# Optimization experiments

Hardware: AMD Instinct MI355X
Metric: run time of the kernel (lower is better)

The kernel has to match this reference:

```python
import numpy as np
import jax
import jax.numpy as jnp
from jax import lax

D_MODEL = 1024
BATCH = 8
SEQ = 2048
DEPTH = 2

CTX_LEN = 256
GRID_W = 64
MIX_DIM = D_MODEL
HEAD_DIM = 64
NA_DIM = MIX_DIM // 2
NA_HEADS = NA_DIM // HEAD_DIM
NA_WIN_ROWS = 8
NA_WIN_COLS = 16
POOL_DIM = MIX_DIM // 4
POOL_WINDOWS = (2, 4, 8, 16)
POOL_GROUPS = len(POOL_WINDOWS)
POOL_GROUP_DIM = POOL_DIM // POOL_GROUPS
ML_DIM = MIX_DIM // 4
ML_HEADS = ML_DIM // HEAD_DIM
ML_CHUNK = 64
ML_CONV_W = 5
ML_N_GATES = 4 * ML_HEADS
IN_COLS = 3 * NA_DIM + POOL_DIM + 4 * ML_DIM + ML_N_GATES
PEER_KEYS = 128
PEER_EXPERTS = PEER_KEYS * PEER_KEYS
PEER_HEADS = 8
PEER_TOPK = 16
PEER_DKEY = 256
PEER_BLOCK = 128
ROPE_BASE = 10000.0
EPS = 1e-6


def _rms(x, g):
    xf = x.astype(jnp.float32)
    y = xf * lax.rsqrt(jnp.mean(xf * xf, axis=-1, keepdims=True) + EPS)
    return (y * g.astype(jnp.float32)).astype(x.dtype)


def _heads(u, n_heads):
    return u.reshape(u.shape[:-1] + (n_heads, HEAD_DIM))


def _split_cols(p):
    sizes = (NA_DIM, NA_DIM, NA_DIM, POOL_DIM, ML_DIM, ML_DIM, ML_DIM, ML_DIM, ML_N_GATES)
    offs = np.cumsum(sizes)[:-1].tolist()
    return jnp.split(p, offs, axis=-1)


def _na_latent(q, k, v, k_ctx, v_ctx, rpb):
    B, S, H, d = q.shape
    R = S // GRID_W
    KR = min(NA_WIN_ROWS, R)
    qg = q.reshape(B, R, GRID_W, H, d)
    kg = k.reshape(B, R, GRID_W, H, d)
    vg = v.reshape(B, R, GRID_W, H, d)
    r = jnp.arange(R)
    r0 = jnp.clip(r - KR // 2, 0, R - KR)
    rows = r0[:, None] + jnp.arange(KR)[None, :]
    k_strip = kg[:, rows]
    v_strip = vg[:, rows]
    cq = jnp.arange(GRID_W)
    c0 = jnp.clip(cq - NA_WIN_COLS // 2, 0, GRID_W - NA_WIN_COLS)
    in_win = (cq[None, :] >= c0[:, None]) & (cq[None, :] < c0[:, None] + NA_WIN_COLS)
    br = rows - r[:, None] + (NA_WIN_ROWS - 1)
    bc = jnp.clip(cq[None, :] - cq[:, None] + (NA_WIN_COLS - 1), 0, 2 * NA_WIN_COLS - 2)
    bias = rpb[:, br[:, None, :, None], bc[None, :, None, :]]
    bias = jnp.transpose(bias, (1, 0, 2, 3, 4)).astype(jnp.float32)
    scale = HEAD_DIM ** -0.5
    s_win = jnp.einsum('brwhd,brkxhd->brhwkx', qg, k_strip).astype(jnp.float32) * scale + bias
    s_win = jnp.where(in_win[:, None, :], s_win, -jnp.inf).reshape(B, R, H, GRID_W, KR * GRID_W)
    s_ctx = jnp.einsum('brwhd,bchd->brhwc', qg, k_ctx).astype(jnp.float32) * scale
    p = jax.nn.softmax(jnp.concatenate([s_win, s_ctx], axis=-1), axis=-1).astype(v.dtype)
    p_win = p[..., :KR * GRID_W].reshape(B, R, H, GRID_W, KR, GRID_W)
    p_ctx = p[..., KR * GRID_W:]
    o = jnp.einsum('brhwkx,brkxhd->brwhd', p_win, v_strip) + jnp.einsum('brhwc,bchd->brwhd', p_ctx, v_ctx)
    return o.reshape(B, S, H * d)


def _na_context(q, k, v):
    s = jnp.einsum('bqhd,bkhd->bhqk', q, k).astype(jnp.float32) * HEAD_DIM ** -0.5
    p = jax.nn.softmax(s, axis=-1).astype(v.dtype)
    o = jnp.einsum('bhqk,bkhd->bqhd', p, v)
    return o.reshape(o.shape[:2] + (NA_DIM,))


def _pool_mix(u, pool_w, pool_scale):
    B, T, _ = u.shape
    ug = u.reshape(B, T, POOL_GROUPS, POOL_GROUP_DIM)
    csum = jnp.concatenate([jnp.zeros((B, 1, POOL_GROUPS, POOL_GROUP_DIM), jnp.float32),
                            jnp.cumsum(ug.astype(jnp.float32), axis=1)], axis=1)
    t = jnp.arange(T)
    outs = []
    for gi, w in enumerate(POOL_WINDOWS):
        lo = jnp.clip(t - w // 2, 0, T - 1)
        hi = jnp.clip(t + (w - w // 2 - 1), 0, T - 1)
        total = csum[:, hi + 1, gi] - csum[:, lo, gi]
        cnt = (hi - lo + 1).astype(jnp.float32)[None, :, None]
        outs.append(total / cnt)
    pooled = jnp.stack(outs, axis=2).astype(u.dtype) - ug
    mixed = jnp.einsum('btgc,gcd->btgd', pooled, pool_w)
    return mixed.reshape(B, T, POOL_DIM) * pool_scale


def _dwconv(u, w):
    C = u.shape[-1]
    return lax.conv_general_dilated(u, w[:, None, :].astype(u.dtype), window_strides=(1,), padding='SAME',
                                    dimension_numbers=('NWC', 'WIO', 'NWC'), feature_group_count=C)


def _axial_rope(T):
    t = jnp.arange(T)
    row = (t // GRID_W).astype(jnp.float32)
    col = (t % GRID_W).astype(jnp.float32)
    nf = HEAD_DIM // 4
    inv = ROPE_BASE ** (-jnp.arange(nf, dtype=jnp.float32) / nf)
    ang = jnp.stack([row[:, None] * inv, col[:, None] * inv], axis=1)
    return jnp.cos(ang), jnp.sin(ang)


def _apply_rope(x, cos, sin):
    xs = x.reshape(x.shape[:-1] + (2, 2, HEAD_DIM // 4))
    a, b = xs[..., 0, :], xs[..., 1, :]
    out = jnp.stack([a * cos - b * sin, a * sin + b * cos], axis=-2)
    return out.reshape(x.shape)


def _mlstm_inputs(uq, uk, uv, ug, conv_w, gate_b, rope):
    qk = jax.nn.silu(_dwconv(jnp.concatenate([uq, uk], axis=-1), conv_w))
    q, k = jnp.split(qk, 2, axis=-1)
    to_h = lambda u: jnp.moveaxis(_heads(u, ML_HEADS).astype(jnp.float32), 2, 1)
    q, k, v = to_h(q), to_h(k), to_h(uv)
    if rope is not None:
        q = _apply_rope(q, *rope)
        k = _apply_rope(k, *rope)
    k = k * HEAD_DIM ** -0.5
    g = ug.astype(jnp.float32) + gate_b.astype(jnp.float32)
    g = jnp.moveaxis(g.reshape(g.shape[:2] + (4, ML_HEADS)), (2, 3), (0, 2))
    gates = (g[0], jax.nn.log_sigmoid(g[1]), g[2], jax.nn.log_sigmoid(g[3]))
    return q, k, v, gates


def _mlstm_chunked(q, k, v, log_i, log_f, state):
    B, H, T, d = q.shape
    L = min(ML_CHUNK, T)
    nc = T // L

    def chunks(a):
        return jnp.moveaxis(a.reshape(a.shape[:2] + (nc, L) + a.shape[3:]), 2, 0)

    lower = jnp.tril(jnp.ones((L, L), dtype=bool))

    def step(carry, inp):
        C, n, m = carry
        qc, kc, vc, ic, fc = inp
        b = jnp.cumsum(fc, axis=-1)
        log_d = jnp.where(lower, b[..., :, None] - b[..., None, :] + ic[..., None, :], -jnp.inf)
        inter = b + m[..., None]
        m_t = jnp.maximum(inter, jnp.max(log_d, axis=-1))
        w_intra = jnp.einsum('bhtd,bhsd->bhts', qc, kc) * jnp.exp(log_d - m_t[..., None])
        w_inter = jnp.exp(inter - m_t)
        num = jnp.einsum('bhts,bhsd->bhtd', w_intra, vc) + w_inter[..., None] * jnp.einsum('bhtd,bhde->bhte', qc, C)
        den = jnp.sum(w_intra, axis=-1) + w_inter * jnp.einsum('bhtd,bhd->bht', qc, n)
        h = num / jnp.maximum(jnp.abs(den), jnp.exp(-m_t))[..., None]
        b_last = b[..., -1]
        log_w = b_last[..., None] - b + ic
        m_new = jnp.maximum(b_last + m, jnp.max(log_w, axis=-1))
        w_s = jnp.exp(log_w - m_new[..., None])
        decay = jnp.exp(b_last + m - m_new)
        C_new = decay[..., None, None] * C + jnp.einsum('bhs,bhsd,bhse->bhde', w_s, kc, vc)
        n_new = decay[..., None] * n + jnp.einsum('bhs,bhsd->bhd', w_s, kc)
        return (C_new, n_new, m_new), h

    state, h = lax.scan(step, state, (chunks(q), chunks(k), chunks(v), chunks(log_i), chunks(log_f)))
    return jnp.moveaxis(h, 0, 2).reshape(B, H, T, d), state


def _mlstm_out(h, uo, norm_g):
    hf = h * lax.rsqrt(jnp.mean(h * h, axis=-1, keepdims=True) + EPS)
    hf = jnp.moveaxis(hf, 1, 2).reshape(h.shape[0], h.shape[2], ML_DIM)
    return (hf * norm_g.astype(jnp.float32)).astype(uo.dtype) * jax.nn.sigmoid(uo)


def _token_mix(xn, hn, w_in, ml_gate_b, na_q_g, na_k_g, na_rpb, pool_w, pool_scale, ml_conv, ml_norm_g,
               need_ctx_out):
    lq, lk, lv, lpool, lmq, lmk, lmv, lmo, lmg = _split_cols(xn @ w_in)
    cq, ck, cv, cpool, cmq, cmk, cmv, cmo, cmg = _split_cols(hn @ w_in)
    qn = lambda u: _rms(_heads(u, NA_HEADS), na_q_g)
    kn = lambda u: _rms(_heads(u, NA_HEADS), na_k_g)
    k_ctx, v_ctx = kn(ck), _heads(cv, NA_HEADS)
    na_lat = _na_latent(qn(lq), kn(lk), _heads(lv, NA_HEADS), k_ctx, v_ctx, na_rpb)
    pool_lat = _pool_mix(lpool, pool_w, pool_scale)
    T = xn.shape[1]
    ql, kl, vl, gl = _mlstm_inputs(lmq, lmk, lmv, lmg, ml_conv, ml_gate_b, _axial_rope(T))
    qc, kc, vc, gc = _mlstm_inputs(cmq, cmk, cmv, cmg, ml_conv, ml_gate_b, None)
    B = xn.shape[0]
    zero = (jnp.zeros((B, ML_HEADS, HEAD_DIM, HEAD_DIM), jnp.float32),
            jnp.zeros((B, ML_HEADS, HEAD_DIM), jnp.float32),
            jnp.zeros((B, ML_HEADS), jnp.float32))
    fl = lambda a: jnp.flip(a, axis=2)
    h_cf, st_f = _mlstm_chunked(qc, kc, vc, gc[0], gc[1], zero)
    h_cb, st_b = _mlstm_chunked(fl(qc), fl(kc), fl(vc), fl(gc[2]), fl(gc[3]), zero)
    h_lf, _ = _mlstm_chunked(ql, kl, vl, gl[0], gl[1], st_f)
    h_lb, _ = _mlstm_chunked(fl(ql), fl(kl), fl(vl), fl(gl[2]), fl(gl[3]), st_b)
    ml_lat = _mlstm_out(h_lf + fl(h_lb), lmo, ml_norm_g)
    y_lat = jnp.concatenate([na_lat, pool_lat, ml_lat], axis=-1)
    if not need_ctx_out:
        return y_lat, None
    na_ctx = _na_context(qn(cq), k_ctx, v_ctx)
    pool_ctx = _pool_mix(cpool, pool_w, pool_scale)
    ml_ctx = _mlstm_out(h_cf + fl(h_cb), cmo, ml_norm_g)
    y_ctx = jnp.concatenate([na_ctx, pool_ctx, ml_ctx], axis=-1)
    return y_lat, y_ctx


def _peer(xn, wq, sub_keys, u_tab, v_tab):
    B, T, D = xn.shape
    n = B * T
    tok = xn.reshape(n, D)
    q = (tok @ wq).reshape(n, PEER_HEADS, 2, PEER_DKEY // 2).astype(jnp.float32)
    s = jnp.einsum('nhpd,hpkd->nhpk', q, sub_keys.astype(jnp.float32))
    s1, i1 = lax.top_k(s[:, :, 0], PEER_TOPK)
    s2, i2 = lax.top_k(s[:, :, 1], PEER_TOPK)
    cand_s = (s1[..., :, None] + s2[..., None, :]).reshape(n, PEER_HEADS, PEER_TOPK * PEER_TOPK)
    cand_i = (i1[..., :, None] * PEER_KEYS + i2[..., None, :]).reshape(n, PEER_HEADS, PEER_TOPK * PEER_TOPK)
    top_s, pos = lax.top_k(cand_s, PEER_TOPK)
    idx = jnp.take_along_axis(cand_i, pos, axis=-1)
    gate = jax.nn.softmax(top_s, axis=-1).astype(xn.dtype)
    nb = n // PEER_BLOCK

    def block(args):
        xb, ib, gb = args
        u_e = u_tab[ib]
        v_e = v_tab[ib]
        a = jax.nn.gelu(jnp.einsum('nd,nhkd->nhk', xb, u_e)) * gb
        return jnp.einsum('nhk,nhkd->nd', a, v_e)

    out = lax.map(block, (tok.reshape(nb, PEER_BLOCK, D),
# ... rest of the reference not shown
```

## Files before the change

kernel.hip:

```cpp
#include <hip/hip_runtime.h>
#include <hip/hip_cooperative_groups.h>
#include <cstdio>
namespace cg = cooperative_groups;

#ifndef MEGA
#define MEGA 1
#endif

typedef unsigned short u16;
typedef __attribute__((ext_vector_type(8))) short bf16x8;
typedef __attribute__((ext_vector_type(4))) float f32x4;

#define ML_ROWS 16384
#define MC_ROWS 2048
#define MT_ROWS 18432
#define INC 2832
#define INC_PAD 2944
#define SLOT 4480
#define SMEM_BYTES 69632
#define NPHASES 25

struct P {
  const float *x, *c, *ctx, *c_ctx, *w_ada, *b_ada, *norm1_g, *w_in, *ml_gate_b, *na_q_g, *na_k_g, *na_rpb,
      *pool_w, *pool_scale, *ml_conv, *ml_norm_g, *w_out, *norm2_g, *peer_wq, *peer_keys, *peer_u, *peer_v;
// ... 50 lines not shown
__device__ __forceinline__ float sigmoidf_(float x) { return 1.f / (1.f + __expf(-x)); }
__device__ __forceinline__ float siluf_(float x) { return x / (1.f + __expf(-x)); }

#define XB_TMO      128
#define XB_XCNT(j)  (256  + 64 * (j))
#define XB_XSUB(j)  (1280 + 64 * (j))
#define XB_XGEN(j)  (2304 + 64 * (j))
#define XB_TOP      3328
#define XB_TOPGEN   3392
#define XCD_BAR_WORDS 3456
#define XB_SPIN_CAP (1u << 18)
#define LAS __attribute__((address_space(3)))
__device__ __forceinline__ unsigned xb_ld(unsigned* p)              { return __hip_atomic_load(p, __ATOMIC_RELAXED, __HIP_MEMORY_SCOPE_AGENT); }
__device__ __forceinline__ unsigned xb_add(unsigned* p, unsigned v) { return __hip_atomic_fetch_add(p, v, __ATOMIC_RELAXED, __HIP_MEMORY_SCOPE_AGENT); }
__device__ __forceinline__ unsigned xb_xcc_id() { return (unsigned)__builtin_amdgcn_s_getreg((3 << 11) | 20) & 0xFu; }
#define XB_SPIN(cond, bar) do { unsigned _sp = 0; while (cond) { __builtin_amdgcn_s_sleep(1); \
    if ((++_sp & 255u) == 0u) { if (xb_ld(&(bar)[XB_TMO])) break; if (_sp > XB_SPIN_CAP) { atomicAdd(&(bar)[XB_TMO], 1u); break; } } } } while (0)
struct XcdBarrier { unsigned* bar; unsigned x; volatile LAS unsigned* st; };
__device__ __forceinline__ XcdBarrier xcd_barrier_post(unsigned* bar, volatile LAS unsigned* st) {
    XcdBarrier b; b.bar = bar; b.x = xb_xcc_id(); b.st = st;
    if (threadIdx.x == 0) (void)xb_add(&bar[XB_XCNT(b.x)], 1u);
    return b;
}
__device__ __forceinline__ void xcd_barrier_complete(unsigned* bar, unsigned x, unsigned& nloc, unsigned& nx) {
    const unsigned G = gridDim.x * gridDim.y * gridDim.z;
    unsigned sum, cnt, mine, sp = 0u;
    for (;;) {
        sum = 0u; cnt = 0u; mine = 0u;
#pragma unroll
        for (unsigned j = 0; j < 16; ++j) { const unsigned c = xb_ld(&bar[XB_XCNT(j)]); sum += c; cnt += (c > 0u) ? 1u : 0u; mine = (j == x) ? c : mine; }
        if (sum == G) break;
        __builtin_amdgcn_s_sleep(1);
        if ((++sp & 255u) == 0u) { if (xb_ld(&bar[XB_TMO])) break; if (sp > XB_SPIN_CAP) { atomicAdd(&bar[XB_TMO], 1u); break; } }
    }
    nloc = mine > 0u ? mine : 1u; nx = cnt > 0u ? cnt : 1u;
}
__device__ __forceinline__ void xcd_barrier(const XcdBarrier& b) {
    asm volatile("s_waitcnt vmcnt(0)" ::: "memory");
    __syncthreads();
    if (threadIdx.x == 0) {
        unsigned* bar = b.bar;
        __builtin_amdgcn_s_waitcnt(0);
        unsigned nloc = b.st[0], nx = b.st[1];
        if (nloc == 0u) { xcd_barrier_complete(bar, b.x, nloc, nx); b.st[0] = nloc; b.st[1] = nx; }
        const unsigned old = xb_add(&bar[XB_XSUB(b.x)], 1u);
        const unsigned gen = old / nloc;
        if (old + 1u == (gen + 1u) * nloc) {
            __builtin_amdgcn_fence(__ATOMIC_RELEASE, "agent");
            asm volatile("s_waitcnt vmcnt(0)" ::: "memory");
            const unsigned og = xb_add(&bar[XB_TOP], 1u);
            const unsigned tg = og / nx;
            if (og + 1u == (tg + 1u) * nx) xb_add(&bar[XB_TOPGEN], 1u);
            else XB_SPIN(xb_ld(&bar[XB_TOPGEN]) == tg, bar);
            __builtin_amdgcn_fence(__ATOMIC_ACQUIRE, "agent");
            xb_add(&bar[XB_XGEN(b.x)], 1u);
            asm volatile("s_waitcnt vmcnt(0)" ::: "memory");
        } else {
            XB_SPIN(xb_ld(&bar[XB_XGEN(b.x)]) == gen, bar);
            __builtin_amdgcn_fence(__ATOMIC_ACQUIRE, "agent");
            asm volatile("s_waitcnt vmcnt(0)" ::: "memory");
        }
    }
    __syncthreads();
}

__device__ __forceinline__ void transpose_item(const float* __restrict__ src, int N, u16* __restrict__ dst, int kt, int nt, float* tl) {
  const int tid = threadIdx.x;
#pragma unroll 4
  for (int i = 0; i < 16; i++) {
    int idx = tid + 256 * i;
    int kk = idx >> 6, nn = idx & 63;
    int n = nt * 64 + nn;
    float v = (n < N) ? src[(size_t)(kt * 64 + kk) * N + n] : 0.f;
    tl[kk * 65 + nn] = v;
  }
  __syncthreads();
#pragma unroll 4
  for (int i = 0; i < 16; i++) {
    int idx = tid + 256 * i;
    int nn = idx >> 6, kk = idx & 63;
    dst[(size_t)(nt * 64 + nn) * 1024 + kt * 64 + kk] = f2bf(tl[kk * 65 + nn]);
  }
  __syncthreads();
}

__device__ __forceinline__ void wst_item(const P& p, int it, float* sm) {
  const int tid = threadIdx.x;
  int l = it >> 8, hp = (it >> 4) & 15, dt = it & 15;
  float* As = sm;
  float* Ks = sm + 64 * 33;
  const float* wq = p.peer_wq + (size_t)l * 1024 * 2048;
  const float* keys = p.peer_keys + ((size_t)l * 16 + hp) * 128 * 128;
  int d = tid & 63, cg_ = tid >> 6;
  float acc[32];
#pragma unroll
  for (int c = 0; c < 32; c++) acc[c] = 0.f;
  for (int jc = 0; jc < 4; jc++) {
    __syncthreads();
#pragma unroll
    for (int i = 0; i < 8; i++) {
      int idx = tid + 256 * i;
      int dd = idx >> 5, j = idx & 31;
      As[dd * 33 + j] = wq[(size_t)(dt * 64 + dd) * 2048 + hp * 128 + jc * 32 + j];
    }
#pragma unroll
    for (int i = 0; i < 16; i++) {
      int idx = tid + 256 * i;
      int k = idx >> 5, j = idx & 31;
      Ks[k * 33 + j] = keys[k * 128 + jc * 32 + j];
    }
    __syncthreads();
    for (int j = 0; j < 32; j++) {
      float a = As[d * 33 + j];
#pragma unroll
      for (int c = 0; c < 32; c++) acc[c] += a * Ks[(cg_ * 32 + c) * 33 + j];
    }
  }
  u16* dst = p.WsT + (size_t)l * 2048 * 1024;
#pragma unroll
  for (int c = 0; c < 32; c++) dst[(size_t)(hp * 128 + cg_ * 32 + c) * 1024 + dt * 64 + d] = f2bf(acc[c]);
  __syncthreads();
}

__device__ __forceinline__ void mod_item(const P& p, int it, float* sm) {
  const int tid = threadIdx.x;
  int l = it / 96, cc = it % 96;
  float* sc = sm;
  float* red = sm + 9216;
  for (int idx = tid; idx < 9216; idx += 256) {
    int r = idx >> 10, k = idx & 1023;
    float v = (r < 8) ? p.c[r * 1024 + k] : p.c_ctx[k];
    sc[idx] = siluf_(v);
  }
  __syncthreads();
  int cl = tid & 63, kg = tid >> 6;
  int col = cc * 64 + cl;
  float acc[9];
#pragma unroll
  for (int r = 0; r < 9; r++) acc[r] = 0.f;
  const float* wa = p.w_ada + (size_t)l * 1024 * 6144;
#pragma unroll 16
  for (int k = kg * 256; k < kg * 256 + 256; k++) {
    float w = wa[(size_t)k * 6144 + col];
#pragma unroll
    for (int r = 0; r < 9; r++) acc[r] += sc[r * 1024 + k] * w;
  }
#pragma unroll
  for (int r = 0; r < 9; r++) red[(kg * 9 + r) * 64 + cl] = acc[r];
  __syncthreads();
  if (kg == 0) {
    float bb = p.b_ada[l * 6144 + col];
#pragma unroll
    for (int r = 0; r < 9; r++) {
      float s = red[(0 * 9 + r) * 64 + cl] + red[(1 * 9 + r) * 64 + cl] + red[(2 * 9 + r) * 64 + cl] + red[(3 * 9 + r) * 64 + cl];
      p.mod[(size_t)(l * 9 + r) * 6144 + col] = s + bb;
    }
  }
  __syncthreads();
}

__device__ __forceinline__ void phase_prologue(const P& p, char* smem) {
  float* sm = (float*)smem;
  const int tid = threadIdx.x;
  const int N_A = 2 * 16 * 46, N_B = 2 * 16 * 16, N_C = 512, N_D = 192, N_E = 4096;
  const int total = N_A + N_B + N_C + N_D + N_E;
  for (int item = blockIdx.x; item < total; item += gridDim.x) {
    int it = item;
    if (it < N_D) { mod_item(p, it, sm); continue; }
    it -= N_D;
    if (it < N_C) { wst_item(p, it, sm); continue; }
    it -= N_C;
    if (it < N_A) {
      int l = it / (16 * 46), r = it % (16 * 46);
      transpose_item(p.w_in + (size_t)l * 1024 * INC, INC, p.WinT + (size_t)l * INC_PAD * 1024, r / 46, r % 46, sm);
      continue;
    }
    it -= N_A;
    if (it < N_B) {
      int l = it >> 8, r = it & 255;
      transpose_item(p.w_out + (size_t)l * 1024 * 1024, 1024, p.WoutT + (size_t)l * 1024 * 1024, r >> 4, r & 15, sm);
      continue;
    }
    it -= N_B;
    {
      if ((it >> 11) == 0) {
        const int lane_ = tid & 63, w_ = tid >> 6;
        const int chunk_ = it & 2047;
#pragma unroll
        for (int rr = 0; rr < 4; rr++) {
          const int R = chunk_ * 16 + w_ * 4 + rr;
          const float4* src = (const float4*)(p.peer_u + (size_t)R * 1024 + lane_ * 16);
          float4 v0 = src[0], v1 = src[1], v2 = src[2], v3 = src[3];
          float mx = fmaxf(fmaxf(fmaxf(fabsf(v0.x), fabsf(v0.y)), fmaxf(fabsf(v0.z), fabsf(v0.w))), fmaxf(fmaxf(fabsf(v1.x), fabsf(v1.y)), fmaxf(fabsf(v1.z), fabsf(v1.w))));
          mx = fmaxf(mx, fmaxf(fmaxf(fmaxf(fabsf(v2.x), fabsf(v2.y)), fmaxf(fabsf(v2.z), fabsf(v2.w))), fmaxf(fmaxf(fabsf(v3.x), fabsf(v3.y)), fmaxf(fabsf(v3.z), fabsf(v3.w)))));
#pragma unroll
          for (int o = 32; o; o >>= 1) mx = fmaxf(mx, __shfl_xor(mx, o));
          const float inv = mx > 0.f ? 127.f / mx : 0.f;
          uint4 o;
          o.x = q8pack(v0.x * inv, v0.y * inv, v0.z * inv, v0.w * inv);
          o.y = q8pack(v1.x * inv, v1.y * inv, v1.z * inv, v1.w * inv);
          o.z = q8pack(v2.x * inv, v2.y * inv, v2.z * inv, v2.w * inv);
          o.w = q8pack(v3.x * inv, v3.y * inv, v3.z * inv, v3.w * inv);
          const unsigned ll = (unsigned)R >> 14, ee = (unsigned)R & 16383u;
          size_t off = ((size_t)((ll * 8u + (unsigned)(lane_ >> 3)) * 16384u + ee)) * 128 + (lane_ & 7) * 16;
          *(uint4*)((unsigned char*)p.Ub + off) = o;
          if (lane_ == 0) p.su[R] = mx * (1.f / 127.f);
        }
        continue;
      }
      int tab = it >> 11;
      int chunk = it & 2047;
      const float scl = tab ? 8.f : 64.f;
      const float4* src = (const float4*)(tab ? p.peer_v : p.peer_u) + (size_t)chunk * 4096;
      unsigned char* dstb = (unsigned char*)(tab ? p.Vb : p.Ub);
#pragma unroll
      for (int i = 0; i < 4; i++) {
        int q = i * 256 + tid;
        float4 v0 = src[q * 4 + 0], v1 = src[q * 4 + 1], v2 = src[q * 4 + 2], v3 = src[q * 4 + 3];
        uint4 o;
        int w_;
        w_ = __builtin_amdgcn_cvt_pk_fp8_f32(v0.x * scl, v0.y * scl, 0, false);
        w_ = __builtin_amdgcn_cvt_pk_fp8_f32(v0.z * scl, v0.w * scl, w_, true);
        o.x = (unsigned)w_;
        w_ = __builtin_amdgcn_cvt_pk_fp8_f32(v1.x * scl, v1.y * scl, 0, false);
        w_ = __builtin_amdgcn_cvt_pk_fp8_f32(v1.z * scl, v1.w * scl, w_, true);
        o.y = (unsigned)w_;
        w_ = __builtin_amdgcn_cvt_pk_fp8_f32(v2.x * scl, v2.y * scl, 0, false);
        w_ = __builtin_amdgcn_cvt_pk_fp8_f32(v2.z * scl, v2.w * scl, w_, true);
        o.z = (unsigned)w_;
        w_ = __builtin_amdgcn_cvt_pk_fp8_f32(v3.x * scl, v3.y * scl, 0, false);
        w_ = __builtin_amdgcn_cvt_pk_fp8_f32(v3.z * scl, v3.w * scl, w_, true);
        o.w = (unsigned)w_;
        {
          unsigned G = (unsigned)chunk * 1024u + (unsigned)q;
          unsigned ll = G >> 20, ee = (G >> 6) & 16383u, cgp = G & 63u;
          size_t off = ((size_t)((ll * 8u + (cgp >> 3)) * 16384u + ee)) * 128 + (cgp & 7u) * 16;
          *(uint4*)(dstb + off) = o;
        }
      }
    }
  }
}

__device__ __forceinline__ void phase_norm(const P& p, int l, int which) {
  const int tid = threadIdx.x, lane = tid & 63, w = tid >> 6;
  const int nrows = (which == 2 && l == 1) ? ML_ROWS : MT_ROWS;
  const float* g = (which == 1 ? p.norm1_g : p.norm2_g) + l * 1024;
  for (int item = blockIdx.x; item * 4 < nrows; item += gridDim.x) {
    int row = item * 4 + w;
    const float* src;
    if (l == 0 && which == 1) src = row < ML_ROWS ? p.x + (size_t)row * 1024 : p.ctx + (size_t)(row - ML_ROWS) * 1024;
    else src = row < ML_ROWS ? p.out + (size_t)row * 1024 : p.hc + (size_t)(row - ML_ROWS) * 1024;
    int mr = row < ML_ROWS ? (row >> 11) : 8;
    const float* modp = p.mod + (size_t)(l * 9 + mr) * 6144;
    const float* sh = modp + (which == 1 ? 0 : 3072);
    const float* sc = modp + (which == 1 ? 1024 : 4096);
    float4 v[4];
    float ss = 0.f;
#pragma unroll
    for (int i = 0; i < 4; i++) {
      v[i] = ((const float4*)src)[i * 64 + lane];
      ss += v[i].x * v[i].x + v[i].y * v[i].y + v[i].z * v[i].z + v[i].w * v[i].w;
    }
    ss = wave_sum(ss);
    float rs = rsqrtf(ss * (1.f / 1024.f) + 1e-6f);
    float ov[16];
    float omax = 0.f;
#pragma unroll
    for (int i = 0; i < 4; i++) {
      int d = (i * 64 + lane) * 4;
      float4 gg = *(const float4*)(g + d);
      float4 s4 = *(const float4*)(sc + d);
      float4 h4 = *(const float4*)(sh + d);
      float o0 = v[i].x * rs * gg.x * (1.f + s4.x) + h4.x;
      float o1 = v[i].y * rs * gg.y * (1.f + s4.y) + h4.y;
      float o2 = v[i].z * rs * gg.z * (1.f + s4.z) + h4.z;
      float o3 = v[i].w * rs * gg.w * (1.f + s4.w) + h4.w;
      uint2 o;
      o.x = pack2(o0, o1);
      o.y = pack2(o2, o3);
      ((uint2*)(p.xn + (size_t)row * 1024))[i * 64 + lane] = o;
      ov[i * 4 + 0] = o0; ov[i * 4 + 1] = o1; ov[i * 4 + 2] = o2; ov[i * 4 + 3] = o3;
      omax = fmaxf(omax, fmaxf(fmaxf(fabsf(o0), fabsf(o1)), fmaxf(fabsf(o2), fabsf(o3))));
    }
    if (which == 2) {
#pragma unroll
      for (int o = 32; o; o >>= 1) omax = fmaxf(omax, __shfl_xor(omax, o));
      const float inv = omax > 0.f ? 127.f / omax : 0.f;
#pragma unroll
      for (int i = 0; i < 4; i++)
        ((unsigned*)(p.xq + (size_t)row * 1024))[i * 64 + lane] = q8pack(ov[i * 4] * inv, ov[i * 4 + 1] * inv, ov[i * 4 + 2] * inv, ov[i * 4 + 3] * inv);
      if (lane == 0) p.sx[row] = omax * (1.f / 127.f);
    }
  }
}

template <int EPI>
__device__ __forceinline__ void phase_gemm(const P& p, int l, const u16* __restrict__ A, const u16* __restrict__ Bt, int mtiles, int ntiles,
                           char* smem) {
  u16* As = (u16*)smem;
  u16* Bs = As + 128 * 72;
  const int tid = threadIdx.x, lane = tid & 63, w = tid >> 6, wm = w >> 1, wn = w & 1;
  const int lr = lane & 15, quad = lane >> 4;
  const int nitems = mtiles * ntiles;
  for (int item = blockIdx.x; item < nitems; item += gridDim.x) {
    int mt = item / ntiles, nt = item - mt * ntiles;
    int m0 = mt * 128, n0 = nt * 128;
    f32x4 acc[4][4];
#pragma unroll
    for (int i = 0; i < 4; i++)
#pragma unroll
      for (int j = 0; j < 4; j++) acc[i][j] = (f32x4){0.f, 0.f, 0.f, 0.f};
    const int r0_ = tid >> 3, ch_ = tid & 7;
    const u16* Ap0 = A + (size_t)(m0 + r0_) * 1024 + ch_ * 8;
    const u16* Bp0 = Bt + (size_t)(n0 + r0_) * 1024 + ch_ * 8;
    uint4 ra0 = *(const uint4*)Ap0, ra1 = *(const uint4*)(Ap0 + 32 * 1024), ra2 = *(const uint4*)(Ap0 + 64 * 1024), ra3 = *(const uint4*)(Ap0 + 96 * 1024);
    uint4 rb0 = *(const uint4*)Bp0, rb1 = *(const uint4*)(Bp0 + 32 * 1024), rb2 = *(const uint4*)(Bp0 + 64 * 1024), rb3 = *(const uint4*)(Bp0 + 96 * 1024);
    for (int kt = 0; kt < 16; kt++) {
      __syncthreads();
      *(uint4*)(As + r0_ * 72 + ch_ * 8) = ra0;
      *(uint4*)(As + (r0_ + 32) * 72 + ch_ * 8) = ra1;
      *(uint4*)(As + (r0_ + 64) * 72 + ch_ * 8) = ra2;
      *(uint4*)(As + (r0_ + 96) * 72 + ch_ * 8) = ra3;
      *(uint4*)(Bs + r0_ * 72 + ch_ * 8) = rb0;
      *(uint4*)(Bs + (r0_ + 32) * 72 + ch_ * 8) = rb1;
      *(uint4*)(Bs + (r0_ + 64) * 72 + ch_ * 8) = rb2;
      *(uint4*)(Bs + (r0_ + 96) * 72 + ch_ * 8) = rb3;
      __syncthreads();
      if (kt < 15) {
        const int ko = (kt + 1) * 64;
        ra0 = *(const uint4*)(Ap0 + ko); ra1 = *(const uint4*)(Ap0 + 32 * 1024 + ko); ra2 = *(const uint4*)(Ap0 + 64 * 1024 + ko); ra3 = *(const uint4*)(Ap0 + 96 * 1024 + ko);
        rb0 = *(const uint4*)(Bp0 + ko); rb1 = *(const uint4*)(Bp0 + 32 * 1024 + ko); rb2 = *(const uint4*)(Bp0 + 64 * 1024 + ko); rb3 = *(const uint4*)(Bp0 + 96 * 1024 + ko);
      }
#pragma unroll
      for (int ks = 0; ks < 2; ks++) {
        bf16x8 a[4], b[4];
#pragma unroll
        for (int i = 0; i < 4; i++) {
          a[i] = *(const bf16x8*)(As + (wm * 64 + i * 16 + lr) * 72 + ks * 32 + quad * 8);
          b[i] = *(const bf16x8*)(Bs + (wn * 64 + i * 16 + lr) * 72 + ks * 32 + quad * 8);
        }
#pragma unroll
        for (int i = 0; i < 4; i++)
#pragma unroll
          for (int j = 0; j < 4; j++) acc[i][j] = __builtin_amdgcn_mfma_f32_16x16x32_bf16(a[i], b[j], acc[i][j], 0, 0, 0);
      }
    }
#pragma unroll
    for (int i = 0; i < 4; i++)
#pragma unroll
      for (int j = 0; j < 4; j++)
#pragma unroll
        for (int r = 0; r < 4; r++) {
          int row = m0 + wm * 64 + i * 16 + quad * 4 + r;
          int col = n0 + wn * 64 + j * 16 + lr;
          float v = acc[i][j][r];
          if (EPI == 0) {
            if (col < INC) {
              p.U[(size_t)row * INC + col] = f2bf(v);
              if (col >= 2816) p.G[row * 16 + (col - 2816)] = v;
            }
          } else if (EPI == 1) {
            int mr = row < ML_ROWS ? (row >> 11) : 8;
            float g1 = p.mod[(size_t)(l * 9 + mr) * 6144 + 2048 + col];
            float sv;
            if (l == 0) sv = row < ML_ROWS ? p.x[(size_t)row * 1024 + col] : p.ctx[(size_t)(row - ML_ROWS) * 1024 + col];
            else sv = p.out[(size_t)row * 1024 + col];
            float* dst = row < ML_ROWS ? p.out + (size_t)row * 1024 + col : p.hc + (size_t)(row - ML_ROWS) * 1024 + col;
            *dst = sv + g1 * v;
          } else {
            p.S[(size_t)row * 2048 + col] = v;
          }
        }
  }
}

__device__ __forceinline__ void vt_item(const P& p, int it, u16* tl);
__device__ __forceinline__ void phase_mixprep(const P& p, int l, char* smem) {
  const int tid = threadIdx.x;
  float* pl = (float*)smem;
  const int N_QK = MT_ROWS * 16 / 256;
  const int N_POOL = (l == 0 ? MT_ROWS : ML_ROWS) / 16;
  const int N_PREP = MT_ROWS / 8;
  const int N_VT = 2304 + 1152;
  const int total = N_QK + N_POOL + N_PREP + N_VT;
  for (int item = blockIdx.x; item < total; item += gridDim.x) {
    int it = item;
    if (it >= N_QK + N_POOL + N_PREP) { vt_item(p, it - (N_QK + N_POOL + N_PREP), (u16*)smem); continue; }
    if (it < N_QK) {
      int gi = it * 256 + tid;
      int row = gi >> 4, sub = gi & 15;
      int qk = sub >> 3, h = sub & 7;
      u16* ptr = p.U + (size_t)row * INC + qk * 512 + h * 64;
      const float* g = (qk ? p.na_k_g : p.na_q_g) + l * 64;
      uint4 v[8];
      float ss = 0.f;
#pragma unroll
      for (int c = 0; c < 8; c++) {
        v[c] = ((const uint4*)ptr)[c];
        float a;
        a = bflo(v[c].x); ss += a * a; a = bfhi(v[c].x); ss += a * a;
        a = bflo(v[c].y); ss += a * a; a = bfhi(v[c].y); ss += a * a;
        a = bflo(v[c].z); ss += a * a; a = bfhi(v[c].z); ss += a * a;
        a = bflo(v[c].w); ss += a * a; a = bfhi(v[c].w); ss += a * a;
      }
      float rs = rsqrtf(ss * (1.f / 64.f) + 1e-6f);
#pragma unroll
      for (int c = 0; c < 8; c++) {
        uint4 o;
        o.x = pack2(bflo(v[c].x) * rs * g[c * 8 + 0], bfhi(v[c].x) * rs * g[c * 8 + 1]);
        o.y = pack2(bflo(v[c].y) * rs * g[c * 8 + 2], bfhi(v[c].y) * rs * g[c * 8 + 3]);
        o.z = pack2(bflo(v[c].z) * rs * g[c * 8 + 4], bfhi(v[c].z) * rs * g[c * 8 + 5]);
        o.w = pack2(bflo(v[c].w) * rs * g[c * 8 + 6], bfhi(v[c].w) * rs * g[c * 8 + 7]);
        ((uint4*)ptr)[c] = o;
      }
      continue;
    }
    it -= N_QK;
    if (it < N_POOL) {
      int row0 = it * 16;
      int base, T;
      if (row0 < ML_ROWS) { base = (row0 >> 11) << 11; T = 2048; }
      else { base = ML_ROWS + (((row0 - ML_ROWS) >> 8) << 8); T = 256; }
      int t0 = row0 - base;
      int ch = tid, g = ch >> 6;
      int wdw = 2 << g;
      __syncthreads();
      {
        float vals[31];
#pragma unroll
        for (int j = 0; j < 31; j++) {
          int tau = t0 - 8 + j;
          bool ok = (tau >= 0) && (tau < T);
          vals[j] = ok ? bf2f(p.U[(size_t)(base + (ok ? tau : t0)) * INC + 1536 + ch]) : 0.f;
        }
        const int hl = wdw / 2, hr = wdw - wdw / 2 - 1;
#pragma unroll
        for (int tt = 0; tt < 16; tt++) {
          int t = t0 + tt;
          int lo = max(t - hl, 0), hi = min(t + hr, T - 1);
          float s = 0.f;
#pragma unroll
          for (int j = 0; j < 31; j++) {
            int rel = j - 8 - tt;
            if (rel >= -8 && rel <= 7) s += (rel >= -hl && rel <= hr) ? vals[j] : 0.f;
          }
          pl[tt * 256 + ch] = s / (float)(hi - lo + 1) - vals[8 + tt];
        }
      }
      __syncthreads();
      float acc[16];
#pragma unroll
      for (int tt = 0; tt < 16; tt++) acc[tt] = 0.f;
      int d = ch & 63;
      const float* pw = p.pool_w + ((size_t)(l * 4 + g) * 64) * 64 + d;
      for (int c = 0; c < 64; c++) {
        float wv = pw[c * 64];
#pragma unroll
        for (int tt = 0; tt < 16; tt++) acc[tt] += pl[tt * 256 + g * 64 + c] * wv;
      }
      float ps = p.pool_scale[l * 256 + ch];
#pragma unroll
      for (int tt = 0; tt < 16; tt++) p.Y[(size_t)(row0 + tt) * 1024 + 512 + ch] = f2bf(acc[tt] * ps);
      continue;
    }
    it -= N_POOL;
    {
      const int row0 = it * 8;
      int base, T;
      if (row0 < ML_ROWS) { base = (row0 >> 11) << 11; T = 2048; }
      else { base = ML_ROWS + (((row0 - ML_ROWS) >> 8) << 8); T = 256; }
      const int t0 = row0 - base;
      const int qk = tid >> 7, hh = (tid >> 5) & 3, ax = (tid >> 4) & 1, f = tid & 15;
      const int ca = qk * 256 + hh * 64 + ax * 32 + f, cb = ca + 16;
      float ua[12], ub[12];
#pragma unroll
      for (int j = 0; j < 12; j++) {
        int tt = t0 + j - 2;
        bool ok = (tt >= 0) && (tt < T);
        const u16* ur = p.U + (size_t)(base + (ok ? tt : t0)) * INC + 1792;
        ua[j] = ok ? bf2f(ur[ca]) : 0.f;
        ub[j] = ok ? bf2f(ur[cb]) : 0.f;
      }
      float wa[5], wb[5];
#pragma unroll
      for (int j = 0; j < 5; j++) { wa[j] = p.ml_conv[(l * 5 + j) * 512 + ca]; wb[j] = p.ml_conv[(l * 5 + j) * 512 + cb]; }
      const float inv = __expf(-(float)f * (9.210340371976184f / 16.f));
#pragma unroll
      for (int i = 0; i < 8; i++) {
        float a = 0.f, b = 0.f;
#pragma unroll
        for (int j = 0; j < 5; j++) { a += wa[j] * ua[i + j]; b += wb[j] * ub[i + j]; }
        a = siluf_(a);
        b = siluf_(b);
        if (row0 < ML_ROWS) {
          int t = t0 + i;
          float pos = (float)(ax == 0 ? (t >> 6) : (t & 63));
          float ang = pos * inv;
          float cs = __cosf(ang), sn = __sinf(ang);
          float oa = a * cs - b * sn, ob = a * sn + b * cs;
          a = oa; b = ob;
        }
        if (qk) { a *= 0.125f; b *= 0.125f; }
        ((u16*)p.MQK)[(size_t)(row0 + i) * 512 + ca] = f2bf(a);
        ((u16*)p.MQK)[(size_t)(row0 + i) * 512 + cb] = f2bf(b);
      }
      if (tid < 128) {
        int gi = tid & 15;
        float gv = p.G[row0 * 16 + tid] + p.ml_gate_b[l * 16 + gi];
        if ((gi >> 2) & 1) gv = fminf(gv, 0.f) - log1pf(__expf(-fabsf(gv)));
        p.G[row0 * 16 + tid] = gv;
      }
    }
  }
}

#define VT_CTX_OFF ((size_t)8 * 8 * 64 * 2048)
#define VTM_CTX_OFF ((size_t)8 * 4 * 64 * 2048)
__device__ __forceinline__ void vt_item(const P& p, int it, u16* tl) {
  const int tid = threadIdx.x;
  int b, h, tt, row0, TK, col0;
  u16* dst;
  if (it < 2048) { b = it >> 8; h = (it >> 5) & 7; tt = it & 31; row0 = b * 2048 + tt * 64; TK = 2048; col0 = 1024 + h * 64; dst = p.VT + (size_t)((b * 8 + h) * 64) * 2048 + tt * 64; }
  else if (it < 2304) { int ci = it - 2048; b = ci >> 5; h = (ci >> 2) & 7; tt = ci & 3; row0 = ML_ROWS + b * 256 + tt * 64; TK = 256; col0 = 1024 + h * 64; dst = p.VT + VT_CTX_OFF + (size_t)((b * 8 + h) * 64) * 256 + tt * 64; }
  else if (it < 2304 + 1024) { int mi = it - 2304; b = mi >> 7; h = (mi >> 5) & 3; tt = mi & 31; row0 = b * 2048 + tt * 64; TK = 2048; col0 = 2304 + h * 64; dst = p.VTm + (size_t)((b * 4 + h) * 64) * 2048 + tt * 64; }
  else { int mi = it - 3328; b = mi >> 4; h = (mi >> 2) & 3; tt = mi & 3; row0 = ML_ROWS + b * 256 + tt * 64; TK = 256; col0 = 2304 + h * 64; dst = p.VTm + VTM_CTX_OFF + (size_t)((b * 4 + h) * 64) * 256 + tt * 64; }
  __syncthreads();
  {
    int i = tid >> 2, part = tid & 3;
    const uint4* src = (const uint4*)(p.U + (size_t)(row0 + i) * INC + col0 + part * 16);
    uint4 v0 = src[0], v1 = src[1];
    unsigned* t32 = (unsigned*)(tl + i * 66 + part * 16);
    t32[0] = v0.x; t32[1] = v0.y; t32[2] = v0.z; t32[3] = v0.w;
    t32[4] = v1.x; t32[5] = v1.y; t32[6] = v1.z; t32[7] = v1.w;
  }
  __syncthreads();
  {
    int d = tid >> 2, part = tid & 3;
    unsigned o[8];
#pragma unroll
    for (int k = 0; k < 8; k++) {
      unsigned lo = tl[(part * 16 + 2 * k) * 66 + d], hi = tl[(part * 16 + 2 * k + 1) * 66 + d];
      o[k] = lo | (hi << 16);
    }
    uint4* dp = (uint4*)(dst + (size_t)d * TK + part * 16);
    dp[0] = make_uint4(o[0], o[1], o[2], o[3]);
    dp[1] = make_uint4(o[4], o[5], o[6], o[7]);
  }
}

__device__ __forceinline__ void attn_item(const P& p, int l, int item, float* sb) {
  const int tid = threadIdx.x, lane = tid & 63, w = tid >> 6, q = lane & 15, quad = lane >> 4;
  const bool latent = item < 2048;
  int b, r = 0, h, qb = 0;
  if (latent) { b = item >> 8; r = (item >> 3) & 31; h = item & 7; }
  else { int ci = item - 2048; b = ci >> 5; qb = (ci >> 3) & 3; h = ci & 7; }
  const int r0 = min(max(r - 4, 0), 24);
  __syncthreads();
  if (latent) {
    int kr = tid >> 5, j = tid & 31;
    if (j < 31) sb[tid] = p.na_rpb[(size_t)((l * 8 + h) * 15 + (r0 + kr - r + 7)) * 31 + j];
  }
  __syncthreads();
  const int qc = w * 16 + q;
  const int qrow = latent ? (b * 2048 + r * 64 + qc) : (ML_ROWS + b * 256 + qb * 64 + qc);
  const int cs = (w == 0) ? 0 : (w == 1) ? 8 : (w == 2) ? 24 : 32;
  const int c0 = min(max(qc - 8, 0), 48);
  const bf16x8 bq0 = *(const bf16x8*)(p.U + (size_t)qrow * INC + h * 64 + quad * 8);
  const bf16x8 bq1 = *(const bf16x8*)(p.U + (size_t)qrow * INC + h * 64 + 32 + quad * 8);
  const int mrow = (q >> 2) * 8 + (q & 3);
  const u16* vt_lat = p.VT + (size_t)((b * 8 + h) * 64 + q) * 2048 + quad * 8;
  const u16* vt_ctx = p.VT + VT_CTX_OFF + (size_t)((b * 8 + h) * 64 + q) * 256 + quad * 8;
  float m = -INFINITY, lsum = 0.f;
  f32x4 o[4];
#pragma unroll
  for (int dt = 0; dt < 4; dt++) o[dt] = (f32x4){0.f, 0.f, 0.f, 0.f};
#pragma unroll 1
  for (int chunk = (latent ? 0 : 2); chunk < 4; chunk++) {
    f32x4 s[4][2];
#pragma unroll
    for (int blk = 0; blk < 4; blk++) {
      int rowbase = (chunk < 2) ? (b * 2048 + (r0 + chunk * 4 + blk) * 64 + cs) : (ML_ROWS + b * 256 + (chunk - 2) * 128 + blk * 32);
#pragma unroll
      for (int T = 0; T < 2; T++) {
        const u16* kp = p.U + (size_t)(rowbase + mrow + T * 4) * INC + 512 + h * 64 + quad * 8;
        bf16x8 a0 = *(const bf16x8*)kp;
        bf16x8 a1 = *(const bf16x8*)(kp + 32);
        f32x4 acc = (f32x4){0.f, 0.f, 0.f, 0.f};
        acc = __builtin_amdgcn_mfma_f32_16x16x32_bf16(a0, bq0, acc, 0, 0, 0);
        acc = __builtin_amdgcn_mfma_f32_16x16x32_bf16(a1, bq1, acc, 0, 0, 0);
        s[blk][T] = acc;
      }
    }
    float mx = -INFINITY;
    if (chunk < 2) {
#pragma unroll
      for (int blk = 0; blk < 4; blk++)
#pragma unroll
        for (int T = 0; T < 2; T++)
#pragma unroll
          for (int rr = 0; rr < 4; rr++) {
            int kc = cs + quad * 8 + T * 4 + rr;
            bool valid = (kc >= c0) && (kc < c0 + 16);
            int bi = (chunk * 4 + blk) * 32 + min(max(kc - qc + 15, 0), 30);
            float v = valid ? (s[blk][T][rr] * 0.125f + sb[bi]) : -INFINITY;
            s[blk][T][rr] = v;
            mx = fmaxf(mx, v);
          }
    } else {
#pragma unroll
      for (int blk = 0; blk < 4; blk++)
#pragma unroll
        for (int T = 0; T < 2; T++)
#pragma unroll
          for (int rr = 0; rr < 4; rr++) {
            float v = s[blk][T][rr] * 0.125f;
            s[blk][T][rr] = v;
            mx = fmaxf(mx, v);
          }
    }
    mx = fmaxf(mx, __shfl_xor(mx, 16));
    mx = fmaxf(mx, __shfl_xor(mx, 32));
    float mn = fmaxf(m, mx);
    float sc = __expf(m - mn);
    lsum *= sc;
#pragma unroll
    for (int dt = 0; dt < 4; dt++) o[dt] *= sc;
    m = mn;
#pragma unroll
    for (int blk = 0; blk < 4; blk++) {
      float pv[8];
#pragma unroll
      for (int T = 0; T < 2; T++)
#pragma unroll
        for (int rr = 0; rr < 4; rr++) {
          float e = __expf(s[blk][T][rr] - mn);
          pv[T * 4 + rr] = e;
          lsum += e;
        }
      union { bf16x8 v; unsigned u[4]; } pk;
      pk.u[0] = pack2(pv[0], pv[1]); pk.u[1] = pack2(pv[2], pv[3]); pk.u[2] = pack2(pv[4], pv[5]); pk.u[3] = pack2(pv[6], pv[7]);
      const u16* vb = (chunk < 2) ? (vt_lat + (r0 + chunk * 4 + blk) * 64 + cs) : (vt_ctx + (chunk - 2) * 128 + blk * 32);
      const size_t dstr = (chunk < 2) ? (size_t)16 * 2048 : (size_t)16 * 256;
#pragma unroll
      for (int dt = 0; dt < 4; dt++) {
        bf16x8 av = *(const bf16x8*)(vb + dt * dstr);
        o[dt] = __builtin_amdgcn_mfma_f32_16x16x32_bf16(av, pk.v, o[dt], 0, 0, 0);
      }
    }
  }
  lsum += __shfl_xor(lsum, 16);
  lsum += __shfl_xor(lsum, 32);
  float il = 1.f / lsum;
#pragma unroll
  for (int dt = 0; dt < 4; dt++) {
    uint2 ov;
    ov.x = pack2(o[dt][0] * il, o[dt][1] * il);
    ov.y = pack2(o[dt][2] * il, o[dt][3] * il);
    *(uint2*)(p.Y + (size_t)qrow * 1024 + h * 64 + dt * 16 + quad * 4) = ov;
  }
}

__device__ __forceinline__ int ml_row(int b, int dir, int j, int pp) {
  if (j < 4) {
    int pos = j * 64 + pp;
    int t = dir ? 255 - pos : pos;
    return ML_ROWS + b * 256 + t;
  } else {
    int pos = (j - 4) * 64 + pp;
    int t = dir ? 2047 - pos : pos;
    return b * 2048 + t;
  }
}

__device__ __forceinline__ void mlstmA_item(const P& p, int it, float* sm) {
  const int tid = threadIdx.x, lane = tid & 63;
// ... 584 lines not shown
```

Before: 3.282 ms.

## Transpose MFMA output for vectorized GEMM epilogue and XCD-aware tile scheduling

Swaps the MFMA operand order so each lane holds four consecutive columns of one row, which lets the epilogue use packed bf16 uint2 and float4 loads and stores instead of scalar strided accesses. It also remaps block-to-tile assignment so blocks on the same XCD (blockIdx & 7) share an M-tile residue class and an N half, aiming for better L2 reuse of A and B panels. The risks are load imbalance when the tile count does not divide evenly across the eight groups, and an assumption that gridDim is a multiple of 8.

```diff
diff --git a/kernel.hip b/kernel.hip
--- a/kernel.hip
+++ b/kernel.hip
@@ -376,9 +376,15 @@
   u16* Bs = As + 128 * 72;
   const int tid = threadIdx.x, lane = tid & 63, w = tid >> 6, wm = w >> 1, wn = w & 1;
   const int lr = lane & 15, quad = lane >> 4;
-  const int nitems = mtiles * ntiles;
-  for (int item = blockIdx.x; item < nitems; item += gridDim.x) {
-    int mt = item / ntiles, nt = item - mt * ntiles;
+  const int xk = blockIdx.x & 7, lb = blockIdx.x >> 3, nb = gridDim.x >> 3;
+  const int mg = xk >> 1;
+  const int nh0 = (ntiles + 1) >> 1;
+  const int nbase = (xk & 1) ? nh0 : 0, nloc = (xk & 1) ? (ntiles - nh0) : nh0;
+  const int mcount = (mtiles - mg + 3) >> 2;
+  const int nlocal = mcount * nloc;
+  for (int li = lb; li < nlocal; li += nb) {
+    int mi = li / nloc;
+    int mt = mg + 4 * mi, nt = nbase + (li - mi * nloc);
     int m0 = mt * 128, n0 = nt * 128;
     f32x4 acc[4][4];
 #pragma unroll
@@ -417,35 +423,36 @@
 #pragma unroll
         for (int i = 0; i < 4; i++)
 #pragma unroll
-          for (int j = 0; j < 4; j++) acc[i][j] = __builtin_amdgcn_mfma_f32_16x16x32_bf16(a[i], b[j], acc[i][j], 0, 0, 0);
+          for (int j = 0; j < 4; j++) acc[i][j] = __builtin_amdgcn_mfma_f32_16x16x32_bf16(b[j], a[i], acc[i][j], 0, 0, 0);
       }
     }
 #pragma unroll
     for (int i = 0; i < 4; i++)
 #pragma unroll
-      for (int j = 0; j < 4; j++)
-#pragma unroll
-        for (int r = 0; r < 4; r++) {
-          int row = m0 + wm * 64 + i * 16 + quad * 4 + r;
-          int col = n0 + wn * 64 + j * 16 + lr;
-          float v = acc[i][j][r];
-          if (EPI == 0) {
-            if (col < INC) {
-              p.U[(size_t)row * INC + col] = f2bf(v);
-              if (col >= 2816) p.G[row * 16 + (col - 2816)] = v;
-            }
-          } else if (EPI == 1) {
-            int mr = row < ML_ROWS ? (row >> 11) : 8;
-            float g1 = p.mod[(size_t)(l * 9 + mr) * 6144 + 2048 + col];
-            float sv;
-            if (l == 0) sv = row < ML_ROWS ? p.x[(size_t)row * 1024 + col] : p.ctx[(size_t)(row - ML_ROWS) * 1024 + col];
-            else sv = p.out[(size_t)row * 1024 + col];
-            float* dst = row < ML_ROWS ? p.out + (size_t)row * 1024 + col : p.hc + (size_t)(row - ML_ROWS) * 1024 + col;
-            *dst = sv + g1 * v;
-          } else {
-            p.S[(size_t)row * 2048 + col] = v;
+      for (int j = 0; j < 4; j++) {
+        const int row = m0 + wm * 64 + i * 16 + lr;
+        const int col = n0 + wn * 64 + j * 16 + quad * 4;
+        const f32x4 v = acc[i][j];
+        if (EPI == 0) {
+          if (col < INC) {
+            uint2 o;
+            o.x = pack2(v[0], v[1]);
+            o.y = pack2(v[2], v[3]);
+            *(uint2*)(p.U + (size_t)row * INC + col) = o;
+            if (col >= 2816) *(float4*)(p.G + row * 16 + (col - 2816)) = make_float4(v[0], v[1], v[2], v[3]);
           }
+        } else if (EPI == 1) {
+          const int mr = row < ML_ROWS ? (row >> 11) : 8;
+          const float4 g1 = *(const float4*)(p.mod + (size_t)(l * 9 + mr) * 6144 + 2048 + col);
+          float4 sv;
+          if (l == 0) sv = row < ML_ROWS ? *(const float4*)(p.x + (size_t)row * 1024 + col) : *(const float4*)(p.ctx + (size_t)(row - ML_ROWS) * 1024 + col);
+          else sv = *(const float4*)(p.out + (size_t)row * 1024 + col);
+          float* dst = row < ML_ROWS ? p.out + (size_t)row * 1024 + col : p.hc + (size_t)(row - ML_ROWS) * 1024 + col;
+          *(float4*)dst = make_float4(sv.x + g1.x * v[0], sv.y + g1.y * v[1], sv.z + g1.z * v[2], sv.w + g1.w * v[3]);
+        } else {
+          *(float4*)(p.S + (size_t)row * 2048 + col) = make_float4(v[0], v[1], v[2], v[3]);
         }
+      }
   }
 }
 
```

Measured after the change: 3.213 ms. 1.02x faster.
